# Optimization experiments

Measured on AMD Instinct MI355X. Metric: run time of the kernel, lower is better.

## Reference

```python
"""YOCO-style hybrid decoder trunk: gated DeltaNet layers, then differential-attention layers sharing one K/V.

Layers [0, DEPTH//2) use gated DeltaNet linear attention (chunked). Each has a combined q/k/v/z/beta/alpha
projection, a causal depthwise conv on q/k/v, L2-normalised q/k, per-head decay and a gated per-head RMSNorm.
The residual stream after the last DeltaNet layer (including its MLP) is projected once to a shared K/V.
Layers [DEPTH//2, DEPTH) use causal NoPE differential attention on that K/V, each with its own query
projection, lambda and sub-LN. Every layer ends with a squared-ReLU MLP. Each sub-layer is post-normalised:
x <- LayerNorm(alpha*x + f(x)).

Input x: (BATCH, SEQ, D_MODEL) float32. Output: (BATCH, SEQ, D_MODEL).
"""
import math
import jax, jax.numpy as jnp
from jax import lax

D_MODEL = 2048
BATCH = 8
SEQ = 4096
DEPTH = 4

N_A_LAYERS = DEPTH // 2
N_B_LAYERS = DEPTH - N_A_LAYERS
GDN_HEADS = 16
GDN_DK = 128
GDN_DV = 128
GDN_QK_WIDTH = GDN_HEADS * GDN_DK
GDN_V_WIDTH = GDN_HEADS * GDN_DV
GDN_CONV_CH = 2 * GDN_QK_WIDTH + GDN_V_WIDTH
GDN_PROJ = GDN_CONV_CH + GDN_V_WIDTH + 2 * GDN_HEADS
CONV_WIDTH = 4
CHUNK = 64
GDN_EPS = 1e-6
DIFF_HEADS = 16
DIFF_DK = D_MODEL // DIFF_HEADS // 2
DIFF_DV = 2 * DIFF_DK
DIFF_Q_WIDTH = 2 * DIFF_HEADS * DIFF_DK
DIFF_V_WIDTH = DIFF_HEADS * DIFF_DV
Q_BLOCK = 128
SUBLN_EPS = 1e-5
D_FF = 4 * D_MODEL
ALPHA = (2 * DEPTH) ** 0.25
BETA = (8 * DEPTH) ** -0.25
LN_EPS = 1e-5


def layer_norm(x, g, b):
    xf = x.astype(jnp.float32)
    mu = jnp.mean(xf, axis=-1, keepdims=True)
    var = jnp.mean(jnp.square(xf - mu), axis=-1, keepdims=True)
    return ((xf - mu) * lax.rsqrt(var + LN_EPS) * g + b).astype(x.dtype)


def rms_norm(x, w, eps):
    xf = x.astype(jnp.float32)
    return (xf * lax.rsqrt(jnp.mean(jnp.square(xf), axis=-1, keepdims=True) + eps) * w).astype(x.dtype)


def l2_normalize(x):
    xf = x.astype(jnp.float32)
    return xf * lax.rsqrt(jnp.sum(jnp.square(xf), axis=-1, keepdims=True) + GDN_EPS)


def causal_conv_silu(u, w):
    S = u.shape[1]
    K = w.shape[0]
    up = jnp.pad(u, ((0, 0), (K - 1, 0), (0, 0)))
    y = up[:, 0:S] * w[0]
    for j in range(1, K):
        y = y + up[:, j:j + S] * w[j]
    return jax.nn.silu(y)


def gated_delta_rule_chunked(q, k, v, g, beta):
    """q,k: [B,H,S,dk] (unit-norm k, scaled q); v: [B,H,S,dv]; g (log decay), beta: [B,H,S].
    Recurrence S_t = exp(g_t) S_{t-1} (I - beta_t k_t k_t^T) + beta_t k_t v_t^T, o_t = S_t^T q_t."""
    B, H, S, dk = q.shape
    dv = v.shape[-1]
    N = S // CHUNK
    q = q.reshape(B, H, N, CHUNK, dk)
    k = k.reshape(B, H, N, CHUNK, dk)
    v = v.reshape(B, H, N, CHUNK, dv)
    beta = beta.reshape(B, H, N, CHUNK)
    g = jnp.cumsum(g.reshape(B, H, N, CHUNK), axis=-1)
    causal = jnp.tril(jnp.ones((CHUNK, CHUNK), dtype=bool))
    strict = jnp.tril(jnp.ones((CHUNK, CHUNK), dtype=bool), k=-1)
    decay = jnp.exp(jnp.where(causal, g[..., :, None] - g[..., None, :], -jnp.inf))
    k_beta = k * beta[..., None]
    lower = jnp.where(strict, jnp.einsum('bhnid,bhnjd->bhnij', k_beta, k) * decay, 0.0)
    tri = lower + jnp.eye(CHUNK, dtype=lower.dtype)
    rhs = jnp.concatenate([v * beta[..., None], k_beta * jnp.exp(g)[..., None]], axis=-1)
    sol = lax.linalg.triangular_solve(tri, rhs, left_side=True, lower=True, unit_diagonal=True)
    u, w = sol[..., :dv], sol[..., dv:]
    attn_intra = jnp.einsum('bhnid,bhnjd->bhnij', q, k) * decay

    def step(state, inp):
        q_n, k_n, u_n, w_n, g_n, a_n = inp
        v_new = u_n - jnp.einsum('bhck,bhkv->bhcv', w_n, state)
        o = (jnp.einsum('bhck,bhkv->bhcv', q_n * jnp.exp(g_n)[..., None], state)
             + jnp.einsum('bhij,bhjv->bhiv', a_n, v_new))
        g_last = g_n[..., -1]
        state = (state * jnp.exp(g_last)[..., None, None]
                 + jnp.einsum('bhck,bhcv->bhkv', k_n * jnp.exp(g_last[..., None] - g_n)[..., None], v_new))
        return state, o

    to_front = lambda t: jnp.moveaxis(t, 2, 0)
    xs = (to_front(q), to_front(k), to_front(u), to_front(w), to_front(g), to_front(attn_intra))
    state0 = jnp.zeros((B, H, dk, dv), jnp.float32)
    _, o = lax.scan(step, state0, xs)
    return jnp.moveaxis(o, 0, 2).reshape(B, H, S, dv)


def gated_deltanet(x, w_in, conv_w, a_log, dt_bias, norm_w, w_out):
    B, S, _ = x.shape
    p = x @ w_in
    qkv = causal_conv_silu(p[..., :GDN_CONV_CH], conv_w)
    z = p[..., GDN_CONV_CH:GDN_CONV_CH + GDN_V_WIDTH]
    b = p[..., GDN_CONV_CH + GDN_V_WIDTH:GDN_CONV_CH + GDN_V_WIDTH + GDN_HEADS]
    a = p[..., GDN_CONV_CH + GDN_V_WIDTH + GDN_HEADS:]
    q = l2_normalize(qkv[..., :GDN_QK_WIDTH].reshape(B, S, GDN_HEADS, GDN_DK)) * (GDN_DK ** -0.5)
    k = l2_normalize(qkv[..., GDN_QK_WIDTH:2 * GDN_QK_WIDTH].reshape(B, S, GDN_HEADS, GDN_DK))
    v = qkv[..., 2 * GDN_QK_WIDTH:].reshape(B, S, GDN_HEADS, GDN_DV).astype(jnp.float32)
    beta = jax.nn.sigmoid(b.astype(jnp.float32))
    g = -jnp.exp(a_log.astype(jnp.float32)) * jax.nn.softplus(a.astype(jnp.float32) + dt_bias.astype(jnp.float32))
    tr = lambda t: jnp.swapaxes(t, 1, 2)
    o = gated_delta_rule_chunked(tr(q), tr(k), tr(v), tr(g), tr(beta))
    o = jnp.swapaxes(o, 1, 2).astype(x.dtype)
    o = rms_norm(o, norm_w, GDN_EPS) * jax.nn.silu(z.reshape(B, S, GDN_HEADS, GDN_DV))
    return o.reshape(B, S, GDN_V_WIDTH) @ w_out


def shared_kv(x, w_kv):
    B, S, _ = x.shape
    kv = x @ w_kv
    k = kv[..., :DIFF_Q_WIDTH].reshape(B, S, DIFF_HEADS, 2, DIFF_DK).transpose(0, 2, 3, 1, 4)
    v = kv[..., DIFF_Q_WIDTH:].reshape(B, S, DIFF_HEADS, DIFF_DV).transpose(0, 2, 1, 3)
    return k, v


def diff_attention(x, w_q, lam_params, subln_w, w_o, k_sh, v_sh, lambda_init):
    B, S, _ = x.shape
    nb = S // Q_BLOCK
    q = (x @ w_q).reshape(B, S, DIFF_HEADS, 2, DIFF_DK).transpose(0, 2, 3, 1, 4)
    qb = q.reshape(B, DIFF_HEADS, 2, nb, Q_BLOCK, DIFF_DK).transpose(3, 0, 1, 2, 4, 5)
    lp = lam_params.astype(jnp.float32)
    lam = jnp.exp(jnp.sum(lp[0] * lp[1])) - jnp.exp(jnp.sum(lp[2] * lp[3])) + lambda_init
    k_pos = jnp.arange(S)
    scale = DIFF_DK ** -0.5

    def block(args):
        q_i, i = args
        s = jnp.einsum('bhcqd,bhckd->bhcqk', q_i, k_sh).astype(jnp.float32) * scale
        q_pos = i * Q_BLOCK + jnp.arange(Q_BLOCK)
        s = jnp.where(k_pos[None, :] <= q_pos[:, None], s, -jnp.inf)
        p = jax.nn.softmax(s, axis=-1)
        attn = p[:, :, 0] - lam * p[:, :, 1]
        return jnp.einsum('bhqk,bhkv->bhqv', attn.astype(v_sh.dtype), v_sh)

    o = lax.map(block, (qb, jnp.arange(nb)))
    o = o.transpose(1, 2, 0, 3, 4).reshape(B, DIFF_HEADS, S, DIFF_DV)
    o = rms_norm(o, subln_w, SUBLN_EPS) * (1.0 - lambda_init)
    return o.transpose(0, 2, 1, 3).reshape(B, S, DIFF_V_WIDTH) @ w_o


def sq_relu_mlp(x, w_up, w_down):
    return jnp.square(jax.nn.relu(x @ w_up)) @ w_down


def setup_inputs(seed: int = 0) -> dict:
    key = jax.random.key(seed)
    ks = jax.random.split(key, 16)
    nrm = lambda k, shape, scale: jax.random.normal(k, shape, jnp.float32) * scale
    x = nrm(ks[0], (BATCH, SEQ, D_MODEL), 1.0)
    gdn_w_in = nrm(ks[1], (N_A_LAYERS, D_MODEL, GDN_PROJ), D_MODEL ** -0.5)
    gdn_conv_w = nrm(ks[2], (N_A_LAYERS, CONV_WIDTH, GDN_CONV_CH), CONV_WIDTH ** -0.5)
    gdn_a_log = jnp.log(jax.random.uniform(ks[3], (N_A_LAYERS, GDN_HEADS), jnp.float32, 1.0, 16.0))
    dt = jnp.exp(jax.random.uniform(ks[4], (N_A_LAYERS, GDN_HEADS), jnp.float32, math.log(1e-3), math.log(1e-1)))
    gdn_dt_bias = dt + jnp.log(-jnp.expm1(-dt))
    gdn_norm_w = 1.0 + nrm(ks[5], (N_A_LAYERS, GDN_DV), 0.02)
    gdn_w_out = nrm(ks[6], (N_A_LAYERS, GDN_V_WIDTH, D_MODEL), GDN_V_WIDTH ** -0.5 * BETA)
    diff_w_q = nrm(ks[7], (N_B_LAYERS, D_MODEL, DIFF_Q_WIDTH), D_MODEL ** -0.5)
    diff_lambda = nrm(ks[8], (N_B_LAYERS, 4, DIFF_DK), 0.1)
    diff_subln_w = 1.0 + nrm(ks[9], (N_B_LAYERS, DIFF_DV), 0.02)
    diff_w_o = nrm(ks[10], (N_B_LAYERS, DIFF_V_WIDTH, D_MODEL), DIFF_V_WIDTH ** -0.5 * BETA)
    shared_w_kv = nrm(ks[11], (D_MODEL, DIFF_Q_WIDTH + DIFF_V_WIDTH), D_MODEL ** -0.5)
    mlp_w_up = nrm(ks[12], (DEPTH, D_MODEL, D_FF), D_MODEL ** -0.5)
    mlp_w_down = nrm(ks[13], (DEPTH, D_FF, D_MODEL), D_FF ** -0.5 * BETA)
    ln_g = 1.0 + nrm(ks[14], (DEPTH, 2, D_MODEL), 0.02)
    ln_b = nrm(ks[15], (DEPTH, 2, D_MODEL), 0.02)
    return {"x": x, "gdn_w_in": gdn_w_in, "gdn_conv_w": gdn_conv_w, "gdn_a_log": gdn_a_log,
            "gdn_dt_bias": gdn_dt_bias, "gdn_norm_w": gdn_norm_w, "gdn_w_out": gdn_w_out,
            "diff_w_q": diff_w_q, "diff_lambda": diff_lambda, "diff_subln_w": diff_subln_w,
            "diff_w_o": diff_w_o, "shared_w_kv": shared_w_kv, "mlp_w_up": mlp_w_up,
            "mlp_w_down": mlp_w_down, "ln_g": ln_g, "ln_b": ln_b}


def reference(x, gdn_w_in, gdn_conv_w, gdn_a_log, gdn_dt_bias, gdn_norm_w, gdn_w_out,
              diff_w_q, diff_lambda, diff_subln_w, diff_w_o, shared_w_kv, mlp_w_up,
              mlp_w_down, ln_g, ln_b):
    k_sh = None
    v_sh = None
    for l in range(DEPTH):
        if l < N_A_LAYERS:
            h = gated_deltanet(x, gdn_w_in[l], gdn_conv_w[l], gdn_a_log[l], gdn_dt_bias[l],
                               gdn_norm_w[l], gdn_w_out[l])
        else:
            j = l - N_A_LAYERS
            lambda_init = 0.8 - 0.6 * math.exp(-0.3 * l)
            h = diff_attention(x, diff_w_q[j], diff_lambda[j], diff_subln_w[j], diff_w_o[j],
                               k_sh, v_sh, lambda_init)
        x = layer_norm(ALPHA * x + h, ln_g[l, 0], ln_b[l, 0])
        x = layer_norm(ALPHA * x + sq_relu_mlp(x, mlp_w_up[l], mlp_w_down[l]), ln_g[l, 1], ln_b[l, 1])
        if l == N_A_LAYERS - 1:
            k_sh, v_sh = shared_kv(x, shared_w_kv)
    return x
```

## Files before the change

### kernel.hip

```cpp
#include <hip/hip_runtime.h>
#include <hip/hip_bf16.h>
#include <cstdio>
#include <cstdint>
#include <cmath>

namespace pg8 {
#define PG8_LAS __attribute__((address_space(3)))
typedef unsigned short bf16_t;
typedef short bf16x8 __attribute__((ext_vector_type(8)));
typedef float f32x4 __attribute__((ext_vector_type(4)));
typedef unsigned u32x4 __attribute__((ext_vector_type(4)));
#define PG8_GAS __attribute__((address_space(1)))
#ifndef PG8_STORE_SC1
#define PG8_STORE_SC1 0
#endif
constexpr int BM = 256, BK = 64, HALF = 128, HTB = HALF * BK * 2  , STAGE_BYTES = 8 * HTB, NXCD = 8, WGM = 8;

__host__ __device__ __forceinline__ int lds_byte(int r, int c) { const int st = (r >> 4) * 2 + (c >> 5), rr = r & 15, cc = c & 31, ob = rr * 64 + cc * 2; return st * 1024 + (ob ^ (((ob >> 9) & 1) << 5)); }
__host__ __device__ __forceinline__ void stage_rc(int b, int& R, int& C) { const int st = b / 1024, sb = b % 1024, swz = sb ^ (((sb >> 9) & 1) << 5); R = (st >> 1) * 16 + swz / 64; C = (st & 1) * 32 + (swz % 64) / 2; }
__host__ __device__ __forceinline__ int perm32(int rho) { const int n = rho >> 4, i = rho & 15; return 8 * (i >> 2) + 4 * n + (i & 3); }

struct Unit { int pm, pn; };
struct Gemm { const bf16_t* A; const bf16_t* Bt; int M, N, K, lda; };

// ... 377 lines not shown
      for(int k=0;k<4;++k){ const unsigned ua=a[k],ub=bq[k];
        d[2*k]=__uint_as_float(ua<<16)-P.lam*__uint_as_float(ub<<16); d[2*k+1]=__uint_as_float(ua&0xffff0000u)-P.lam*__uint_as_float(ub&0xffff0000u); }
      float s=0.f;
      #pragma unroll
      for(int k=0;k<8;++k)s+=d[k]*d[k];
      s+=__shfl_xor(s,1);s+=__shfl_xor(s,2);s+=__shfl_xor(s,4);s+=__shfl_xor(s,8);
      const float rs=P.post*__builtin_amdgcn_rsqf(s*(1.f/128.f)+1e-5f);
      u32x4 w; w[0]=cvtpk_s(d[0]*rs*wa[0],d[1]*rs*wa[1]); w[1]=cvtpk_s(d[2]*rs*wa[2],d[3]*rs*wa[3]); w[2]=cvtpk_s(d[4]*rs*wb[0],d[5]*rs*wb[1]); w[3]=cvtpk_s(d[6]*rs*wb[2],d[7]*rs*wb[3]);
      *(__attribute__((address_space(1))) u32x4*)(Ow+(long)row*DM+ch*8)=w; } }
  asm volatile("s_waitcnt lgkmcnt(0)\n\ts_barrier":::"memory");
  if(ATTN_PRIO&&wid>=4)__builtin_amdgcn_s_setprio(0);
  #undef DMA_K
  #undef DMA_V
  #undef CMASK
  #undef START
  #undef RESC
  #undef ROT
}
constexpr int ATTN_LDS_BYTES=LDS_BYTES;
template<int THRL=8> __device__ __forceinline__ void phase(char*lds,const Params&P,int grid,int block){
  const int vcu=(grid%8==0)?(block%8)*(grid/8)+block/8:block;
  for(int v=vcu;v<256;v+=grid){ const int bh=v>>1,p=v&1;
    for(int i=0;i<16;++i){ const int s=2*(i>>1)+p; const int qb=(i&1)?31-s:s; unit<THRL>(bh>>4,bh&15,qb,P,lds); } }
}
#undef SBAR
#undef WAIT_BAR
}
constexpr int NWAVES = 8;
#ifndef MK_PER_PHASE
#define MK_PER_PHASE 0
#endif

constexpr int BATCH = 8, SEQ = 4096, DMODEL = 2048, MROWS = BATCH * SEQ, DFF = 8192, NHEADS = 16, HD = 128;
constexpr int GDN_PROJ = 8224, GDN_MAIN = 8192, CONVC = 6144, NCG = MROWS / 64;
constexpr float ALPHA_RES = 1.6817928305074292f;
constexpr float LN_EPS = 1e-5f, GDN_EPS = 1e-6f, SUBLN_EPS = 1e-5f;
constexpr int N_PHASES = 39;

constexpr size_t MiB = 1u << 20;
constexpr size_t WS_CTL = 0, CTL_ZERO_BYTES = 1 * MiB;
constexpr size_t WS_ONES = 1 * MiB, WS_ZEROS = WS_ONES + 8192, WS_MU = WS_ONES + 65536, WS_RSTD = WS_MU + 131072;
constexpr size_t WS_BETA = 2 * MiB, WS_G = 4 * MiB;
constexpr size_t WS_HALO = 9 * MiB;
constexpr size_t WS_WA = 27 * MiB, WS_WB = 60 * MiB;
constexpr size_t WS_ATTN = 27 * MiB;
constexpr size_t WS_XB = 92 * MiB;
constexpr size_t WS_Y = 220 * MiB;
constexpr size_t WS_R1 = 476 * MiB;
constexpr size_t WS_END = 988 * MiB;
constexpr size_t QTR = 128 * MiB;
constexpr int CW_TMO = 0;
constexpr int CW_BAR = 4096;

constexpr int RING_OFF = 0, RING_BYTES = 131072;
constexpr int LDSCTL_OFF = RING_BYTES, MISC_OFF = LDSCTL_OFF + 320;
constexpr int LDS_BYTES = 147456;
static_assert(MISC_OFF + 128 <= LDS_BYTES, "LDS map");

#define GAS __attribute__((address_space(1)))
#define LAS __attribute__((address_space(3)))
typedef unsigned short bf16;
typedef unsigned v4u __attribute__((ext_vector_type(4)));
typedef unsigned v2u __attribute__((ext_vector_type(2)));
typedef float f32x4 __attribute__((ext_vector_type(4)));
typedef float f32x16 __attribute__((ext_vector_type(16)));
typedef short bf16x8 __attribute__((ext_vector_type(8)));
typedef GAS unsigned gu32;
typedef GAS unsigned long long gu64;
#define RLX_AGENT __ATOMIC_RELAXED, __HIP_MEMORY_SCOPE_AGENT
#define LDS_WAIT() asm volatile("s_waitcnt lgkmcnt(0)" ::: "memory")
#define VM_WAIT() asm volatile("s_waitcnt vmcnt(0)" ::: "memory")
#define WG_BAR() asm volatile("s_waitcnt lgkmcnt(0)\n\ts_barrier" ::: "memory")
typedef float f32x2_t_ __attribute__((ext_vector_type(2))); typedef __bf16 bf16x2_t_ __attribute__((ext_vector_type(2)));
__device__ __forceinline__ unsigned pk2(float lo, float hi) { f32x2_t_ v = {lo, hi}; bf16x2_t_ b = __builtin_convertvector(v, bf16x2_t_); return __builtin_bit_cast(unsigned, b); }
__device__ __forceinline__ unsigned f2bf(float f) { return pk2(f, 0.f) & 0xffffu; }
__device__ __forceinline__ float bflo(unsigned w) { return __builtin_bit_cast(float, w << 16); }
__device__ __forceinline__ float bfhi(unsigned w) { return __builtin_bit_cast(float, w & 0xffff0000u); }
__device__ __forceinline__ float bf2f(bf16 h) { return __builtin_bit_cast(float, (unsigned)h << 16); }
__device__ __forceinline__ float fast_exp(float x) { return __builtin_amdgcn_exp2f(x * 1.4426950408889634f); }
__device__ __forceinline__ float silu_f(float x) { return x * __builtin_amdgcn_rcpf(1.f + __expf(-x)); }

#define XB_TMO      128
#define XB_XCNT(j)  (256  + 64 * (j))
#define XB_XSUB(j)  (1280 + 64 * (j))
#define XB_XGEN(j)  (2304 + 64 * (j))
#define XB_TOP      3328
#define XB_TOPGEN   3392
#define XCD_BAR_WORDS 3456
#define XB_SPIN_CAP (1u << 18)

__device__ __forceinline__ unsigned xb_ld(unsigned* p)              { return __hip_atomic_load(p, __ATOMIC_RELAXED, __HIP_MEMORY_SCOPE_AGENT); }
__device__ __forceinline__ unsigned xb_add(unsigned* p, unsigned v) { return __hip_atomic_fetch_add(p, v, __ATOMIC_RELAXED, __HIP_MEMORY_SCOPE_AGENT); }
__device__ __forceinline__ unsigned xb_xcc_id() { return (unsigned)__builtin_amdgcn_s_getreg((3 << 11) | 20) & 0xFu; }
#define XB_SPIN(cond, bar) do { unsigned _sp = 0; while (cond) { __builtin_amdgcn_s_sleep(1); \
    if ((++_sp & 255u) == 0u) { if (xb_ld(&(bar)[XB_TMO])) break; if (_sp > XB_SPIN_CAP) { atomicAdd(&(bar)[XB_TMO], 1u); break; } } } } while (0)

struct XcdBarrier {
    unsigned* bar; unsigned x;
    volatile LAS unsigned* st;
};
__device__ __forceinline__ XcdBarrier xcd_barrier_post(unsigned* bar, volatile LAS unsigned* st) {
    XcdBarrier b; b.bar = bar; b.x = xb_xcc_id(); b.st = st;
    if (threadIdx.x == 0) (void)xb_add(&bar[XB_XCNT(b.x)], 1u);
    return b;
}
__device__ __forceinline__ void xcd_barrier_complete(unsigned* bar, unsigned x, unsigned& nloc, unsigned& nx) {
    const unsigned G = gridDim.x * gridDim.y * gridDim.z;
    unsigned sum, cnt, mine, sp = 0u;
    for (;;) {
// ... 250 lines not shown
                    for (int k = 0; k < 8; ++k) { const int tk = 32 * th + 8 * q + k; v[k] = bf2f(Ks[tk * G2_TS + dk]) * __expf(gl - gcs[tk]); }
                    v4u w; w.x = pk2(v[0], v[1]); w.y = pk2(v[2], v[3]); w.z = pk2(v[4], v[5]); w.w = pk2(v[6], v[7]); if (!(PROBE_G2_NOSCAT && palt)) *(GAS v4u*)(dst + 8 * q) = w; else asm volatile("" :: "v"(w)); } }
        }
        __syncthreads();
        if (!((G2_SKIP & 1) && palt)) {
            const int nl = lane & 15, q = lane >> 4; const bool isK = wid >= 4;
            float rsc[16];
#pragma unroll
            for (int b = 0; b < 4; ++b)
#pragma unroll
                for (int r = 0; r < 4; ++r) { const int row = 16 * b + 4 * q + r; rsc[4 * b + r] = isK ? bts[row] * __expf(gcs[row]) : bts[row]; }
            bf16x4 Tq[4], Aq[6];
#pragma unroll
            for (int b = 0; b < 4; ++b) Tq[b] = *(const LAS bf16x4*)(Tb + b * 256 + nl * 16 + 4 * q);
            Aq[0] = *(const LAS bf16x4*)(An + (16 + nl) * G2_ANS + 4 * q);
            Aq[1] = *(const LAS bf16x4*)(An + (32 + nl) * G2_ANS + 4 * q);      Aq[2] = *(const LAS bf16x4*)(An + (32 + nl) * G2_ANS + 16 + 4 * q);
            Aq[3] = *(const LAS bf16x4*)(An + (48 + nl) * G2_ANS + 4 * q);      Aq[4] = *(const LAS bf16x4*)(An + (48 + nl) * G2_ANS + 16 + 4 * q);   Aq[5] = *(const LAS bf16x4*)(An + (48 + nl) * G2_ANS + 32 + 4 * q);
#pragma unroll
            for (int t = 0; t < 2; ++t) {
                const int cc = 32 * (wid & 3) + 16 * t + nl;
                const LAS bf16* src = (isK ? Ks : Vs) + cc;
                f32x4 R[4];
#pragma unroll
                for (int b = 0; b < 4; ++b)
#pragma unroll
                    for (int r = 0; r < 4; ++r) R[b][r] = rsc[4 * b + r] * bf2f(src[(16 * b + 4 * q + r) * G2_TS]);
                const f32x4 z4 = {0.f, 0.f, 0.f, 0.f};
                const f32x4 y0 = MFMA16K16(Tq[0], pack4(R[0]), z4); const bf16x4 y0b = pack4(y0);
                f32x4 c1 = MFMA16K16(Aq[0], y0b, R[1]);
                const f32x4 y1 = MFMA16K16(Tq[1], pack4(c1), z4); const bf16x4 y1b = pack4(y1);
                f32x4 c2 = MFMA16K16(Aq[1], y0b, R[2]); c2 = MFMA16K16(Aq[2], y1b, c2);
                const f32x4 y2 = MFMA16K16(Tq[2], pack4(c2), z4); const bf16x4 y2b = pack4(y2);
                f32x4 c3 = MFMA16K16(Aq[3], y0b, R[3]); c3 = MFMA16K16(Aq[4], y1b, c3); c3 = MFMA16K16(Aq[5], y2b, c3);
                const f32x4 y3 = MFMA16K16(Tq[3], pack4(c3), z4); const bf16x4 y3b = pack4(y3);
                if (!isK) {
                    LAS bf16* dst = Us + cc * G2_US + 4 * q;
                    *(LAS bf16x4*)(dst) = y0b; *(LAS bf16x4*)(dst + 16) = y1b; *(LAS bf16x4*)(dst + 32) = y2b; *(LAS bf16x4*)(dst + 48) = y3b;
                } else {
#pragma unroll
                    for (int r = 0; r < 4; ++r) { Ws[(4 * q + r) * G2_TS + cc] = (bf16)y0b[r]; Ws[(16 + 4 * q + r) * G2_TS + cc] = (bf16)y1b[r]; Ws[(32 + 4 * q + r) * G2_TS + cc] = (bf16)y2b[r]; Ws[(48 + 4 * q + r) * G2_TS + cc] = (bf16)y3b[r]; }
                }
            }
        }
        __syncthreads();
#pragma unroll
        for (int k = 0; k < 2; ++k) { const int pc = tid + 512 * k, dv = pc >> 3, c8 = pc & 7;
            const v2u lo = *(const LAS v2u*)(Us + dv * G2_US + 8 * c8), hi2 = *(const LAS v2u*)(Us + dv * G2_US + 8 * c8 + 4);
            *(GAS v4u*)G2_ST((row0 + (dv & 63)) * GDN_MAIN + 4096 + h * HD + (dv >> 6) * 64 + 8 * c8) = (v4u){lo.x, lo.y, hi2.x, hi2.y}; }
#pragma unroll
        for (int k = 0; k < 2; ++k) { const int ch = tid + 512 * k, i = ch >> 4, c8 = ch & 15; *(GAS v4u*)((palt ? palt + (((row0 + i) * DMODEL + h * HD + 8 * c8) & 0x7ffffffull) : wbuf + (row0 + i) * DMODEL + h * HD + 8 * c8)) = *(const LAS v4u*)(Ws + i * G2_TS + 8 * c8); }
    }
#undef G2_ST
#undef G2_LOAD_RAW
}

constexpr int G3_STS = 136, G3_VTS = 72;
constexpr int G3_ST = 0, G3_VT = G3_ST + 64 * G3_STS * 2, G3_OT = G3_VT + 64 * G3_VTS * 2, G3_WT = G3_OT + 64 * G3_VTS * 2, G3_QT = G3_WT + 64 * G3_STS * 2, G3_KT = G3_QT + 64 * G3_STS * 2,
              G3_PT = G3_KT + 128 * G3_VTS * 2, G3_UT = G3_PT + 64 * G3_VTS * 2, G3_END = G3_UT + 64 * G3_VTS * 2;
static_assert(G3_END <= RING_BYTES, "G3 LDS");
__device__ __forceinline__ void gdn_scan_phase(LAS unsigned char* lds, bf16* p_, const bf16* wbuf_, const bf16* attn_, const float* g_, int vcu, int G, bf16* oalt_ = nullptr) {
    GAS bf16* const p = (GAS bf16*)p_; const GAS bf16* const wbuf = (const GAS bf16*)wbuf_; const GAS bf16* const attn = (const GAS bf16*)attn_; const GAS float* const g = (const GAS float*)g_; GAS bf16* const oalt = (GAS bf16*)oalt_;
    int tid_ = threadIdx.x; asm volatile("" : "+v"(tid_));
    const int tid = tid_, lane = tid & 63, wid = __builtin_amdgcn_readfirstlane(tid >> 6), r32 = lane & 31, hi = lane >> 5;
    const int role = wid >> 2, a = (wid >> 1) & 1, bb = wid & 1, r = wid >> 1;
    LAS bf16* ST = (LAS bf16*)(lds + G3_ST); LAS bf16* VT = (LAS bf16*)(lds + G3_VT); LAS bf16* OT = (LAS bf16*)(lds + G3_OT);
    LAS bf16* WT = (LAS bf16*)(lds + G3_WT); LAS bf16* QT = (LAS bf16*)(lds + G3_QT); LAS bf16* KT = (LAS bf16*)(lds + G3_KT); LAS bf16* PT = (LAS bf16*)(lds + G3_PT); LAS bf16* UT = (LAS bf16*)(lds + G3_UT);
    for (int unit = vcu; unit < BATCH * NHEADS * 2; unit += G) {
        const int bh = unit >> 1, e = unit & 1, b = bh >> 4, h = bh & 15;
        for (int i = tid; i < G3_VT / 4; i += NWAVES * 64) ((LAS unsigned*)lds)[i] = 0u;
        f32x16 Sacc = {};
        const int r16a = tid >> 4, c16 = tid & 15, r8 = tid >> 3, c8 = tid & 7;
        const GAS bf16* gW = wbuf + (size_t)r16a * DMODEL + h * HD + 8 * c16;
        const GAS bf16* gQ = p + (size_t)r16a * GDN_MAIN + h * HD + 8 * c16;
        const GAS bf16* gK = p + (size_t)r16a * GDN_MAIN + 2048 + h * HD + 8 * c16;
        const GAS bf16* gP = attn + (size_t)r8 * 64 + 8 * c8;
        const GAS bf16* gU = p + (size_t)r8 * GDN_MAIN + 4096 + h * HD + e * 64 + 8 * c8;
        LAS bf16* sW = WT + r16a * G3_STS + 8 * c16; LAS bf16* sQ = QT + r16a * G3_STS + 8 * c16;
        LAS bf16* sK = KT + (2 * r16a + (c16 >> 3)) * G3_VTS + 8 * (c16 & 7);
        LAS bf16* sP = PT + r8 * G3_VTS + 8 * c8; LAS bf16* sU = UT + r8 * G3_VTS + 8 * c8;
        GAS bf16* oRow = (oalt ? oalt : p + 4096) + h * HD + e * 64; const size_t oPitch = oalt ? DMODEL : GDN_MAIN;
        const LAS bf16* aRd = (role == 0 ? WT : QT) + (32 * a + r32) * G3_STS + 8 * hi;
        const LAS bf16* sRd = ST + (32 * bb + r32) * G3_STS + 8 * hi; const LAS bf16* vRd = VT + (32 * bb + r32) * G3_VTS + 8 * hi;
        const LAS bf16* uRd = UT + (32 * bb + r32) * G3_VTS + 32 * a + 4 * hi; const LAS bf16* pRd = PT + (32 * a + r32) * G3_VTS + 8 * hi; const LAS bf16* kRd = KT + (32 * r + r32) * G3_VTS + 8 * hi;
        LAS bf16* vWr = VT + (32 * bb + r32) * G3_VTS + 32 * a + 4 * hi; LAS bf16* sWr = ST + (32 * bb + r32) * G3_STS + 32 * r + 4 * hi;
        v4u gw0, gw1, gq0, gq1, gk0, gk1, gp0, gu0; float dd;
#define G3_LOAD(nn) do { const size_t row0_ = (size_t)b * SEQ + (size_t)(nn) * 64; \
            gw0 = *(const GAS v4u*)(gW + row0_ * DMODEL); gw1 = *(const GAS v4u*)(gW + (row0_ + 32) * DMODEL); \
            gq0 = *(const GAS v4u*)(gQ + row0_ * GDN_MAIN); gq1 = *(const GAS v4u*)(gQ + (row0_ + 32) * GDN_MAIN); \
            gk0 = *(const GAS v4u*)(gK + row0_ * GDN_MAIN); gk1 = *(const GAS v4u*)(gK + (row0_ + 32) * GDN_MAIN); \
            gp0 = *(const GAS v4u*)(gP + ((size_t)(b * 64 + (nn)) * 16 + h) * 4096); gu0 = *(const GAS v4u*)(gU + row0_ * GDN_MAIN); \
            dd = __expf(g[(row0_ + 63) * 16 + h]); } while (0)
        G3_LOAD(0);
        __syncthreads();
#pragma unroll 1
        for (int n = 0; n < 64; ++n) {
            const size_t row0_ = (size_t)b * SEQ + (size_t)n * 64; const int nn = (n + 1 < 64) ? n + 1 : n;
            *(LAS v4u*)(sW) = gw0; *(LAS v4u*)(sW + 32 * G3_STS) = gw1; *(LAS v4u*)(sQ) = gq0; *(LAS v4u*)(sQ + 32 * G3_STS) = gq1;
            *(LAS v4u*)(sK) = gk0; *(LAS v4u*)(sK + 64 * G3_VTS) = gk1; *(LAS v4u*)(sP) = gp0; *(LAS v4u*)(sU) = gu0;
            const float dcur = dd;
            WG_BAR();
            G3_LOAD(nn);
            f32x16 acc_ = {};
#pragma unroll
            for (int s = 0; s < 8; ++s) acc_ = MFMA32(*(const LAS bf16x8*)(aRd + 16 * s), *(const LAS bf16x8*)(sRd + 16 * s), acc_);
            if (role == 0) {
#pragma unroll
// ... 107 lines not shown
#define REP_P0 1
#endif
#ifndef REP_G1
#define REP_G1 1
#endif
#ifndef REP_G2
#define REP_G2 1
#endif
#ifndef REP_G3
#define REP_G3 1
#endif
#ifndef REP_G4
#define REP_G4 1
#endif
#ifndef REP_G5
#define REP_G5 1
#endif
#ifndef REP_G6
#define REP_G6 1
#endif
#ifndef REP_G7
#define REP_G7 1
#endif
#ifndef REP_G8
#define REP_G8 1
#endif
#ifndef REP_G9
#define REP_G9 1
#endif
#ifndef REP_D1
#define REP_D1 1
#endif
#ifndef REP_D2
#define REP_D2 1
#endif
#ifndef REP_D3
#define REP_D3 1
#endif
#ifndef REP_D4
#define REP_D4 1
#endif
#ifndef REP_D5
#define REP_D5 1
#endif
#ifndef REP_D6U
#define REP_D6U 1
#endif
#ifndef REP_D6D
#define REP_D6D 1
#endif
#ifndef REP_D7
#define REP_D7 1
#endif
#ifndef REP_BA
#define REP_BA 1
#endif
#ifndef PROBE_NOSTORE
#define PROBE_NOSTORE 0
#endif
struct Args { const float* in[16]; float* out; unsigned char* ws; int ph_lo, ph_hi; };
__global__ void __launch_bounds__(NWAVES * 64, 2) yoco_fwd(Args args) {
    extern __shared__ __attribute__((aligned(16))) unsigned char lds_raw[];
    LAS unsigned char* lds = (LAS unsigned char*)lds_raw;
    volatile LAS unsigned* MISC = (volatile LAS unsigned*)(lds + MISC_OFF);
    const int tid = threadIdx.x, lane = tid & 63, wave = __builtin_amdgcn_readfirstlane(tid >> 6);
    const int G = gridDim.x, bx = blockIdx.x, vcu = (G % 8 == 0) ? (bx % 8) * (G / 8) + bx / 8 : bx;
    const int gw = vcu * NWAVES + wave, NGW = G * NWAVES, gtid = vcu * NWAVES * 64 + tid, NGT = G * NWAVES * 64;
    const float* ln_g = args.in[14]; const float* ln_b = args.in[15];
    for (int u = tid; u < (LDS_BYTES - LDSCTL_OFF) / 4; u += NWAVES * 64) ((LAS unsigned*)(lds + LDSCTL_OFF))[u] = 0u;
    __syncthreads();
    XcdBarrier bar; bar.bar = (unsigned*)(args.ws + WS_CTL) + CW_BAR; bar.x = 0; bar.st = nullptr;
    if (!MK_PER_PHASE) bar = xcd_barrier_post((unsigned*)(args.ws + WS_CTL) + CW_BAR, MISC + 8);
    const int lo = args.ph_lo, hi = args.ph_hi;
#define IN(k) (lo <= (k) && (k) < hi)
#define FRESH_LANE() int ln_ = lane; asm volatile("" : "+v"(ln_)); unsigned char* ws_ = args.ws; asm volatile("" : "+s"(ws_)); int gw_ = gw, vcu_ = vcu, bx_ = bx; asm volatile("" : "+s"(gw_), "+s"(vcu_), "+s"(bx_))
#define x_in         (args.in[0])
#define gdn_w_in     (args.in[1])
#define gdn_conv_w   (args.in[2])
#define gdn_a_log    (args.in[3])
#define gdn_dt_bias  (args.in[4])
#define gdn_norm_w   (args.in[5])
#define gdn_w_out    (args.in[6])
#define diff_w_q     (args.in[7])
#define diff_lambda  (args.in[8])
#define diff_subln_w (args.in[9])
#define diff_w_o     (args.in[10])
#define shared_w_kv  (args.in[11])
#define mlp_w_up     (args.in[12])
#define mlp_w_down   (args.in[13])
#define beta  ((float*)(ws_ + WS_BETA))
#define gdec  ((float*)(ws_ + WS_G))
#define halo  ((bf16*)(ws_ + WS_HALO))
#define WA    ((bf16*)(ws_ + WS_WA))
#define WB    ((bf16*)(ws_ + WS_WB))
#define attnb ((bf16*)(ws_ + WS_ATTN))
#define XB    ((bf16*)(ws_ + WS_XB))
#define HB    ((bf16*)(ws_ + WS_Y))
#define WBUF  ((bf16*)(ws_ + WS_Y + QTR))
#define R1    ((bf16*)(ws_ + WS_R1))
#define Kb    (R1)
#define Vb    (R1 + QTR / 2)
#define Qb    (R1 + 2 * (QTR / 2))
#define HID   (Qb)
#define SEAM(k) do { if (!MK_PER_PHASE && (k) + 1 < hi) xcd_barrier(bar); } while (0)

    for (int rep_ = 0; rep_ < REP_P0; ++rep_) if (EN_P0 && IN(0)) { FRESH_LANE();
        for (int m = gw_; m < MROWS; m += NGW) row_to_bf16(x_in + (size_t)m * DMODEL, XB + (size_t)m * DMODEL, ln_);
        convert_w(lds, gw_, NGW, wave, ln_, gdn_w_in, DMODEL, GDN_PROJ, 0, GDN_PROJ, WA, 0);
        SEAM(0);
    }
    for (int l = 0; l < 2; ++l) {
        const int pb = 1 + 9 * l;
        for (int rep_ = 0; rep_ < REP_G1; ++rep_) if (EN_G1 && IN(pb + 0)) { FRESH_LANE();
            pg8::Gemm g{XB, WA, MROWS, GDN_MAIN, DMODEL, DMODEL}; pg8::StaticOrder S; S.init(MROWS, GDN_MAIN, G, bx_);
            pg8::EpiStore<0> E{R1, GDN_MAIN, 0, 0, -1, 1.f, halo};
            pg8::gemm_phase<pg8::EpiStore<0>, pg8::StaticOrder, PG8_ALIGN, PG8_SP2>(lds + RING_OFF, g, S, E);
            { int ln2_ = lane; asm volatile("" : "+v"(ln2_));
              for (int rb_ = 0; rb_ < REP_BA; ++rb_) ba_proj(XB, WA, gdn_a_log + l * 16, gdn_dt_bias + l * 16, beta, gdec, gw_, NGW, ln2_); }
            SEAM(pb + 0);
        }
        for (int rep_ = 0; rep_ < REP_G2; ++rep_) if (EN_G2 && IN(pb + 1)) { FRESH_LANE(); gdn_chunk_phase(lds, R1, halo, beta, gdec, WBUF, attnb, gdn_conv_w + (size_t)l * 4 * CONVC, vcu_, G, (rep_ + 1 < REP_G2) ? (bf16*)args.out : nullptr); SEAM(pb + 1); }
        for (int rep_ = 0; rep_ < REP_G3; ++rep_) if (EN_G3 && IN(pb + 2)) { FRESH_LANE(); gdn_scan_phase(lds, R1, WBUF, attnb, gdec, vcu_, G, (rep_ + 1 < REP_G3) ? (bf16*)args.out : nullptr); SEAM(pb + 2); }
        for (int rep_ = 0; rep_ < REP_G4; ++rep_) if (EN_G4 && IN(pb + 3)) { FRESH_LANE();
            gdn_gate_phase(R1, gdn_norm_w + l * HD, gw_, NGW, ln_, (rep_ + 1 < REP_G4) ? (bf16*)args.out : nullptr);
            convert_w(lds, gw_, NGW, wave, ln_, gdn_w_out + (size_t)l * DMODEL * DMODEL, DMODEL, DMODEL, 0, DMODEL, WA, 0);
            convert_w(lds, gw_, NGW, wave, ln_, mlp_w_up + (size_t)l * DMODEL * DFF, DMODEL, DFF, 0, DFF, WB, 0);
            SEAM(pb + 3);
        }
        for (int rep_ = 0; rep_ < REP_G5; ++rep_) if (EN_G5 && IN(pb + 4)) { FRESH_LANE();
            pg8::Gemm g{R1 + 4096, WA, MROWS, DMODEL, DMODEL, GDN_MAIN}; pg8::StaticOrder S; S.init(MROWS, DMODEL, G, bx_);
            pg8::EpiStore<0> E{(rep_ + 1 < REP_G5) ? (bf16*)args.out : HB, DMODEL, 0, 0, -1, 1.f, nullptr};
            pg8::gemm_phase<pg8::EpiStore<0>, pg8::StaticOrder, PG8_ALIGN, PG8_SP2>(lds + RING_OFF, g, S, E);
            SEAM(pb + 4);
        }
        const float* g1 = ln_g + (size_t)(l * 2) * DMODEL; const float* b1 = ln_b + (size_t)(l * 2) * DMODEL;
        for (int rep_ = 0; rep_ < REP_G6; ++rep_) if (EN_G6 && IN(pb + 5)) { FRESH_LANE();
            ln_pass_b(XB, HB, g1, b1, XB, nullptr, ALPHA_RES, gw_, NGW, ln_);
            convert_w(lds, gw_, NGW, wave, ln_, mlp_w_down + (size_t)l * DFF * DMODEL, DFF, DMODEL, 0, DMODEL, WA, 0);
            SEAM(pb + 5);
        }
        for (int rep_ = 0; rep_ < REP_G7; ++rep_) if (EN_G7 && IN(pb + 6)) { FRESH_LANE();
            pg8::Gemm g{XB, WB, MROWS, DFF, DMODEL, DMODEL}; pg8::StaticOrder S; S.init(MROWS, DFF, G, bx_);
            pg8::EpiStore<1> E{R1, DFF, 0, 0, -1, 1.f, nullptr};
            pg8::gemm_phase<pg8::EpiStore<1>, pg8::StaticOrder, PG8_ALIGN, PG8_SP2>(lds + RING_OFF, g, S, E);
            SEAM(pb + 6);
        }
        for (int rep_ = 0; rep_ < REP_G8; ++rep_) if (EN_G8 && IN(pb + 7)) { FRESH_LANE();
            pg8::Gemm g{R1, WA, MROWS, DMODEL, DFF, DFF}; pg8::StaticOrder S; S.init(MROWS, DMODEL, G, bx_);
            pg8::EpiStore<0> E{(rep_ + 1 < REP_G8) ? (bf16*)args.out : HB, DMODEL, 0, 0, -1, 1.f, nullptr};
            pg8::gemm_phase<pg8::EpiStore<0>, pg8::StaticOrder, PG8_ALIGN, PG8_SP2>(lds + RING_OFF, g, S, E);
            SEAM(pb + 7);
        }
        for (int rep_ = 0; rep_ < REP_G9; ++rep_) if (EN_G9 && IN(pb + 8)) { FRESH_LANE();
            const float* g2 = ln_g + (size_t)(l * 2 + 1) * DMODEL; const float* b2 = ln_b + (size_t)(l * 2 + 1) * DMODEL;
            ln_pass_b(XB, HB, g2, b2, XB, nullptr, ALPHA_RES, gw_, NGW, ln_);
            if (l == 0) convert_w(lds, gw_, NGW, wave, ln_, gdn_w_in + (size_t)DMODEL * GDN_PROJ, DMODEL, GDN_PROJ, 0, GDN_PROJ, WA, 0);
            else { convert_w(lds, gw_, NGW, wave, ln_, shared_w_kv, DMODEL, 2 * DMODEL, 0, 2 * DMODEL, WA, 0);
                   convert_w(lds, gw_, NGW, wave, ln_, diff_w_q, DMODEL, DMODEL, 0, DMODEL, WA, 2 * DMODEL); }
            SEAM(pb + 8);
        }
    }
    for (int j = 0; j < 2; ++j) {
        const int pb = 19 + 10 * j, L = 2 + j;
        for (int rep_ = 0; rep_ < REP_D1; ++rep_) if (EN_D1 && IN(pb + 0)) { FRESH_LANE();
            const int N = (j == 0) ? 3 * DMODEL : DMODEL;
            pg8::Gemm g{XB, WA, MROWS, N, DMODEL, DMODEL}; pg8::StaticOrder S; S.init(MROWS, N, G, bx_);
            pg8::EpiStore<0> E{(j == 0) ? Kb : Qb, DMODEL, (j == 0) ? DMODEL : 0, QTR / 2, (j == 0) ? 2 : 0, dattn::C2, nullptr};
            pg8::gemm_phase<pg8::EpiStore<0>, pg8::StaticOrder, PG8_ALIGN, PG8_SP2>(lds + RING_OFF, g, S, E);
            SEAM(pb + 0);
        }
        for (int rep_ = 0; rep_ < REP_D2; ++rep_) if (EN_D2 && IN(pb + 1)) { FRESH_LANE();
            const float lambda_init = 0.8f - 0.6f * expf(-0.3f * (float)L);
            const float* lp = diff_lambda + (size_t)j * 256;
            const float e1 = wave_sum(lp[ln_] * lp[64 + ln_]), e2 = wave_sum(lp[128 + ln_] * lp[192 + ln_]);
// ... 73 lines not shown
```

Baseline: 15.11 ms.

## Split GDN chunk phase into two independent 4-wave groups with LDS barriers

Adds a new chunk-phase variant in which the 512-thread block is split into two 256-thread groups. Each group processes its own (chunk, head) unit in a private LDS region and synchronises with a counter-based group barrier instead of block-wide __syncthreads. Raw inputs for the next unit are register-prefetched, so loads overlap with compute. The LDS control block is moved to the end of LDS to make room for the two group regions. The aim is to cut block-wide barrier stalls and latency in this phase, at the cost of higher register pressure and spin-wait overhead.

```diff
diff --git a/kernel.hip b/kernel.hip
--- a/kernel.hip
+++ b/kernel.hip
@@ -453,9 +453,10 @@
 constexpr int CW_TMO = 0;
 constexpr int CW_BAR = 4096;
 
+constexpr int LDS_BYTES_C = 147456;
 constexpr int RING_OFF = 0, RING_BYTES = 131072;
-constexpr int LDSCTL_OFF = RING_BYTES, MISC_OFF = LDSCTL_OFF + 320;
-constexpr int LDS_BYTES = 147456;
+constexpr int LDSCTL_OFF = LDS_BYTES_C - 512, MISC_OFF = LDSCTL_OFF + 320;
+constexpr int LDS_BYTES = LDS_BYTES_C;
 static_assert(MISC_OFF + 128 <= LDS_BYTES, "LDS map");
 
 #define GAS __attribute__((address_space(1)))
@@ -812,6 +813,182 @@
     }
 #undef G2_ST
 #undef G2_LOAD_RAW
+}
+
+constexpr int H2_AD = 0, H2_GC = 4096, H2_BT = 4352, H2_AN = 4608, H2_TB = H2_AN + 64 * G2_ANS * 2, H2_Q = H2_TB + 2048, H2_K = H2_Q + 64 * G2_TS * 2, H2_V = H2_K + 64 * G2_TS * 2, H2_GSZ = H2_V + 64 * G2_TS * 2;
+static_assert(2 * H2_GSZ <= LDSCTL_OFF && H2_GSZ % 16 == 0, "G2 (two groups) LDS");
+__device__ __forceinline__ void grp_bar(LAS unsigned* cnt, unsigned& tgt, int lane) {
+    asm volatile("s_waitcnt lgkmcnt(0)" ::: "memory");
+    if (lane == 0) __hip_atomic_fetch_add(cnt, 1u, __ATOMIC_RELAXED, __HIP_MEMORY_SCOPE_WORKGROUP);
+    tgt += 4u;
+    while (*(volatile LAS unsigned*)cnt < tgt) __builtin_amdgcn_s_sleep(1);
+    asm volatile("" ::: "memory");
+}
+__device__ __forceinline__ void gdn_chunk_phase2(LAS unsigned char* lds, bf16* p_, const bf16* halo_, const float* beta_, float* g_, bf16* wbuf_, bf16* attn_, const float* conv_w_, int vcu, int G, bf16* palt_ = nullptr) {
+#define G2_ST(off) ((palt ? palt + ((size_t)(off) & 0x7ffffffull) : p + (size_t)(off)))
+    int tid_ = threadIdx.x; asm volatile("" : "+v"(tid_));
+    const int tid0 = tid_;
+    GAS bf16* const p = (GAS bf16*)p_; const GAS bf16* const halo = (const GAS bf16*)halo_; const GAS float* const beta = (const GAS float*)beta_; GAS float* const g = (GAS float*)g_;
+    GAS bf16* const wbuf = (GAS bf16*)wbuf_; GAS bf16* const attn = (GAS bf16*)attn_; const GAS float* const conv_w = (const GAS float*)conv_w_; GAS bf16* const palt = (GAS bf16*)palt_;
+    const int grp = __builtin_amdgcn_readfirstlane(tid0 >> 8);
+    LAS unsigned* cnt = (LAS unsigned*)(lds + LDSCTL_OFF + 128 + 64 * grp);
+    __syncthreads(); if (tid0 == 0) { *(LAS unsigned*)(lds + LDSCTL_OFF + 128) = 0u; *(LAS unsigned*)(lds + LDSCTL_OFF + 192) = 0u; } __syncthreads();
+    unsigned tgt = 0u;
+    LAS unsigned char* gb = lds + grp * H2_GSZ;
+    LAS bf16* Qs = (LAS bf16*)(gb + H2_Q); LAS bf16* Ks = (LAS bf16*)(gb + H2_K); LAS bf16* Vs = (LAS bf16*)(gb + H2_V);
+    LAS float* Ad = (LAS float*)(gb + H2_AD); LAS float* gcs = (LAS float*)(gb + H2_GC); LAS float* bts = (LAS float*)(gb + H2_BT);
+    LAS bf16* An = (LAS bf16*)(gb + H2_AN); LAS bf16* Tb = (LAS bf16*)(gb + H2_TB);
+    asm volatile("" : "+v"(Qs), "+v"(Ks), "+v"(Vs), "+v"(Ad), "+v"(gcs), "+v"(bts), "+v"(An), "+v"(Tb));
+    v4u rawv[3][7]; float gpre = 0.f, bpre = 0.f;
+#define H2_LOAD_RAW(uu, LN, W4) do { const int cg_ = (uu) >> 4, h_ = (uu) & 15, n_ = cg_ & 63; const size_t r0_ = (size_t)cg_ * 64; const int cgp_l = (LN) & 15, tA_l = 16 * (W4) + 4 * ((LN) >> 4); \
+        _Pragma("unroll") for (int X = 0; X < 3; ++X) { const int col_ = X * 2048 + h_ * HD + 8 * cgp_l; \
+            _Pragma("unroll") for (int rr = 0; rr < 7; ++rr) { const int rel = tA_l - 3 + rr; v4u v = {0u, 0u, 0u, 0u}; \
+                if (rel >= 0) v = *(const GAS v4u*)(p + (r0_ + rel) * GDN_MAIN + col_); \
+                else if (n_ > 0) v = *(const GAS v4u*)(halo + ((size_t)(cg_ - 1) * 3 + (rel + 3)) * CONVC + col_); \
+                rawv[X][rr] = v; } } \
+        if ((W4) == 0) { gpre = g[(r0_ + (LN)) * 16 + h_]; bpre = beta[(r0_ + (LN)) * 16 + h_]; } } while (0)
+    const int u0 = 2 * vcu + grp, ustep = 2 * G;
+    if (u0 < NCG * NHEADS) H2_LOAD_RAW(u0, (tid0 & 63), __builtin_amdgcn_readfirstlane((tid0 >> 6) & 3));
+    for (int u = u0; u < NCG * NHEADS; u += ustep) {
+        const int cg = u >> 4, h = u & 15; const size_t row0 = (size_t)cg * 64;
+        int tl_ = tid0; asm volatile("" : "+v"(tl_));
+        const int tid = tl_, lane = tid & 63, w4 = __builtin_amdgcn_readfirstlane((tid >> 6) & 3), gt = tid & 255, r32 = lane & 31, hi = lane >> 5;
+        {
+            const int cgp = lane & 15, sub = lane >> 4, tA = 16 * w4 + 4 * sub;
+#pragma unroll
+            for (int X = 0; X < 3; ++X) {
+                const int col = X * 2048 + h * HD + 8 * cgp;
+                asm volatile("" : "+v"(rawv[X][0]), "+v"(rawv[X][1]), "+v"(rawv[X][2]), "+v"(rawv[X][3]), "+v"(rawv[X][4]), "+v"(rawv[X][5]), "+v"(rawv[X][6]));
+                float wj[4][8];
+#pragma unroll
+                for (int j = 0; j < 4; ++j) { const f32x4 wa = *(const GAS f32x4*)(conv_w + (size_t)j * CONVC + col), wb = *(const GAS f32x4*)(conv_w + (size_t)j * CONVC + col + 4);
+#pragma unroll
+                    for (int c = 0; c < 4; ++c) { wj[j][c] = wa[c]; wj[j][4 + c] = wb[c]; } }
+                float o[4][8];
+#pragma unroll
+                for (int t = 0; t < 4; ++t)
+#pragma unroll
+                    for (int c = 0; c < 8; ++c) o[t][c] = 0.f;
+#pragma unroll
+                for (int rr = 0; rr < 7; ++rr) { const v4u v = rawv[X][rr]; const float rw[8] = {bflo(v.x), bfhi(v.x), bflo(v.y), bfhi(v.y), bflo(v.z), bfhi(v.z), bflo(v.w), bfhi(v.w)};
+#pragma unroll
+                    for (int t = 0; t < 4; ++t) { const int j = rr - t; if (j >= 0 && j < 4) {
+#pragma unroll
+                            for (int c = 0; c < 8; ++c) o[t][c] += wj[j][c] * rw[c]; } } }
+                LAS bf16* T = X == 0 ? Qs : (X == 1 ? Ks : Vs);
+#pragma unroll
+                for (int t = 0; t < 4; ++t) { float s = 0.f;
+#pragma unroll
+                    for (int c = 0; c < 8; ++c) { o[t][c] = silu_f(o[t][c]); s += o[t][c] * o[t][c]; }
+                    if (X < 2) { s = sum16(s); const float f = (X == 0 ? 0.08838834764831845f : 1.f) * __builtin_amdgcn_rsqf(s + GDN_EPS);
+#pragma unroll
+                        for (int c = 0; c < 8; ++c) o[t][c] *= f; }
+                    v4u w0; w0.x = pk2(o[t][0], o[t][1]); w0.y = pk2(o[t][2], o[t][3]); w0.z = pk2(o[t][4], o[t][5]); w0.w = pk2(o[t][6], o[t][7]);
+                    *(LAS v4u*)(T + (tA + t) * G2_TS + 8 * cgp) = w0; }
+                asm volatile("" ::: "memory");
+            }
+            if (w4 == 0) {
+                float gv = gpre;
+#pragma unroll
+                for (int o_ = 1; o_ < 64; o_ <<= 1) { const float t = __shfl_up(gv, o_); if (lane >= o_) gv += t; }
+                gcs[lane] = gv; bts[lane] = bpre; if (!palt) g[(row0 + lane) * 16 + h] = gv;
+            }
+        }
+        grp_bar(cnt, tgt, lane);
+        if (u + ustep < NCG * NHEADS) H2_LOAD_RAW(u + ustep, lane, w4);
+        {
+            const int rb = w4 >> 1, cb = w4 & 1; const int j = 32 * cb + r32; const float gj = gcs[j];
+            GAS bf16* at = palt ? palt + (((size_t)u * 4096 + 0x4000000ull) & 0x7ffffffull) : attn + (size_t)u * 4096;
+#pragma unroll
+            for (int pass = 0; pass < 2; ++pass) {
+                f32x16 acc = {};
+                if (!(rb == 0 && cb == 1)) {
+                    const LAS bf16* Ar = (pass == 0 ? Ks : Qs) + (32 * rb + r32) * G2_TS + 8 * hi; const LAS bf16* Br = Ks + (32 * cb + r32) * G2_TS + 8 * hi;
+#pragma unroll
+                    for (int s = 0; s < 8; ++s) acc = MFMA32(*(const LAS bf16x8*)(Ar + 16 * s), *(const LAS bf16x8*)(Br + 16 * s), acc);
+                }
+#pragma unroll
+                for (int r = 0; r < 16; ++r) { const int i = 32 * rb + (r & 3) + 8 * (r >> 2) + 4 * hi; const float gi = gcs[i];
+                    if (pass == 0) { const float d = (i > j) ? __expf(gi - gj) : 0.f; const float a = (i > j) ? bts[i] * acc[r] * d : 0.f; An[i * G2_ANS + j] = (bf16)f2bf(-a);
+                        if ((i >> 4) == (j >> 4)) Ad[(i >> 4) * 256 + (i & 15) * 16 + (j & 15)] = a; }
+                    else { const float d = (i >= j) ? __expf(gi - gj) : 0.f; at[i * 64 + j] = (bf16)f2bf((i >= j) ? acc[r] * d : 0.f); } }
+            }
+        }
+        grp_bar(cnt, tgt, lane);
+        if (w4 == 0) {
+            const int b = lane >> 4, c = lane & 15; float t[16];
+            const LAS float* Ab = Ad + b * 256;
+#pragma unroll
+            for (int i = 0; i < 16; ++i) {
+                float ti = (i == c) ? 1.f : 0.f;
+#pragma unroll
+                for (int j4 = 0; j4 < (i + 3) / 4; ++j4) { const f32x4 a = *(const LAS f32x4*)(Ab + i * 16 + 4 * j4);
+#pragma unroll
+                    for (int k = 0; k < 4; ++k) if (4 * j4 + k < i) ti -= a[k] * t[4 * j4 + k]; }
+                t[i] = ti;
+            }
+#pragma unroll
+            for (int i = 0; i < 16; ++i) Tb[b * 256 + i * 16 + c] = (bf16)f2bf(t[i]);
+        } else {
+            const int tt = gt - 64;
+            for (int pc = tt; pc < 1024; pc += 192) { const int i = pc >> 4, cgp = pc & 15; const float e = __expf(gcs[i]); const v4u v = *(const LAS v4u*)(Qs + i * G2_TS + 8 * cgp); v4u w;
+                w.x = pk2(bflo(v.x) * e, bfhi(v.x) * e); w.y = pk2(bflo(v.y) * e, bfhi(v.y) * e); w.z = pk2(bflo(v.z) * e, bfhi(v.z) * e); w.w = pk2(bflo(v.w) * e, bfhi(v.w) * e);
+                *(GAS v4u*)G2_ST((row0 + i) * GDN_MAIN + h * HD + 8 * cgp) = w; }
+            const float gl = gcs[63];
+            for (int task = tt; task < 256; task += 192) { const int dk = task & 127, th = task >> 7;
+                GAS bf16* dst = G2_ST((row0 + (dk >> 1)) * GDN_MAIN + 2048 + h * HD + (dk & 1) * 64 + 32 * th);
+#pragma unroll
+                for (int q = 0; q < 4; ++q) { float v[8];
+#pragma unroll
+                    for (int k = 0; k < 8; ++k) { const int tk = 32 * th + 8 * q + k; v[k] = bf2f(Ks[tk * G2_TS + dk]) * __expf(gl - gcs[tk]); }
+                    v4u w; w.x = pk2(v[0], v[1]); w.y = pk2(v[2], v[3]); w.z = pk2(v[4], v[5]); w.w = pk2(v[6], v[7]); *(GAS v4u*)(dst + 8 * q) = w; } }
+        }
+        grp_bar(cnt, tgt, lane);
+        {
+            const int nl = lane & 15, q = lane >> 4; const bool isK = w4 >= 2;
+            float rsc[16];
+#pragma unroll
+            for (int b = 0; b < 4; ++b)
+#pragma unroll
+                for (int r = 0; r < 4; ++r) { const int row = 16 * b + 4 * q + r; rsc[4 * b + r] = isK ? bts[row] * __expf(gcs[row]) : bts[row]; }
+            bf16x4 Tq[4], Aq[6];
+#pragma unroll
+            for (int b = 0; b < 4; ++b) Tq[b] = *(const LAS bf16x4*)(Tb + b * 256 + nl * 16 + 4 * q);
+            Aq[0] = *(const LAS bf16x4*)(An + (16 + nl) * G2_ANS + 4 * q);
+            Aq[1] = *(const LAS bf16x4*)(An + (32 + nl) * G2_ANS + 4 * q);      Aq[2] = *(const LAS bf16x4*)(An + (32 + nl) * G2_ANS + 16 + 4 * q);
+            Aq[3] = *(const LAS bf16x4*)(An + (48 + nl) * G2_ANS + 4 * q);      Aq[4] = *(const LAS bf16x4*)(An + (48 + nl) * G2_ANS + 16 + 4 * q);   Aq[5] = *(const LAS bf16x4*)(An + (48 + nl) * G2_ANS + 32 + 4 * q);
+#pragma unroll
+            for (int t = 0; t < 4; ++t) {
+                const int cc = 64 * (w4 & 1) + 16 * t + nl;
+                const LAS bf16* src = (isK ? Ks : Vs) + cc;
+                f32x4 R[4];
+#pragma unroll
+                for (int b = 0; b < 4; ++b)
+#pragma unroll
+                    for (int r = 0; r < 4; ++r) R[b][r] = rsc[4 * b + r] * bf2f(src[(16 * b + 4 * q + r) * G2_TS]);
+                const f32x4 z4 = {0.f, 0.f, 0.f, 0.f};
+                const f32x4 y0 = MFMA16K16(Tq[0], pack4(R[0]), z4); const bf16x4 y0b = pack4(y0);
+                f32x4 c1 = MFMA16K16(Aq[0], y0b, R[1]);
+                const f32x4 y1 = MFMA16K16(Tq[1], pack4(c1), z4); const bf16x4 y1b = pack4(y1);
+                f32x4 c2 = MFMA16K16(Aq[1], y0b, R[2]); c2 = MFMA16K16(Aq[2], y1b, c2);
+                const f32x4 y2 = MFMA16K16(Tq[2], pack4(c2), z4); const bf16x4 y2b = pack4(y2);
+                f32x4 c3 = MFMA16K16(Aq[3], y0b, R[3]); c3 = MFMA16K16(Aq[4], y1b, c3); c3 = MFMA16K16(Aq[5], y2b, c3);
+                const f32x4 y3 = MFMA16K16(Tq[3], pack4(c3), z4); const bf16x4 y3b = pack4(y3);
+                if (!isK) {
+                    GAS bf16* dst = G2_ST((row0 + (cc & 63)) * GDN_MAIN + 4096 + h * HD + (cc >> 6) * 64 + 4 * q);
+                    *(GAS bf16x4*)(dst) = y0b; *(GAS bf16x4*)(dst + 16) = y1b; *(GAS bf16x4*)(dst + 32) = y2b; *(GAS bf16x4*)(dst + 48) = y3b;
+                } else {
+                    GAS bf16* dst = palt ? palt + (((row0 + 4 * q) * DMODEL + h * HD + cc) & 0x7ffffffull) : wbuf + (row0 + 4 * q) * DMODEL + h * HD + cc;
+#pragma unroll
+                    for (int r = 0; r < 4; ++r) { dst[(size_t)r * DMODEL] = (bf16)y0b[r]; dst[(size_t)(16 + r) * DMODEL] = (bf16)y1b[r]; dst[(size_t)(32 + r) * DMODEL] = (bf16)y2b[r]; dst[(size_t)(48 + r) * DMODEL] = (bf16)y3b[r]; }
+                }
+            }
+        }
+        grp_bar(cnt, tgt, lane);
+    }
+#undef H2_LOAD_RAW
+#undef G2_ST
+    __syncthreads();
 }
 
 constexpr int G3_STS = 136, G3_VTS = 72;
@@ -1025,6 +1202,14 @@
 #ifndef REP_D7
 #define REP_D7 1
 #endif
+#ifndef G2_VER
+#define G2_VER 2
+#endif
+#if G2_VER == 2
+#define G2_FN gdn_chunk_phase2
+#else
+#define G2_FN gdn_chunk_phase
+#endif
 #ifndef REP_BA
 #define REP_BA 1
 #endif
@@ -1092,7 +1277,7 @@
               for (int rb_ = 0; rb_ < REP_BA; ++rb_) ba_proj(XB, WA, gdn_a_log + l * 16, gdn_dt_bias + l * 16, beta, gdec, gw_, NGW, ln2_); }
             SEAM(pb + 0);
         }
-        for (int rep_ = 0; rep_ < REP_G2; ++rep_) if (EN_G2 && IN(pb + 1)) { FRESH_LANE(); gdn_chunk_phase(lds, R1, halo, beta, gdec, WBUF, attnb, gdn_conv_w + (size_t)l * 4 * CONVC, vcu_, G, (rep_ + 1 < REP_G2) ? (bf16*)args.out : nullptr); SEAM(pb + 1); }
+        for (int rep_ = 0; rep_ < REP_G2; ++rep_) if (EN_G2 && IN(pb + 1)) { FRESH_LANE(); G2_FN(lds, R1, halo, beta, gdec, WBUF, attnb, gdn_conv_w + (size_t)l * 4 * CONVC, vcu_, G, (rep_ + 1 < REP_G2) ? (bf16*)args.out : nullptr); SEAM(pb + 1); }
         for (int rep_ = 0; rep_ < REP_G3; ++rep_) if (EN_G3 && IN(pb + 2)) { FRESH_LANE(); gdn_scan_phase(lds, R1, WBUF, attnb, gdec, vcu_, G, (rep_ + 1 < REP_G3) ? (bf16*)args.out : nullptr); SEAM(pb + 2); }
         for (int rep_ = 0; rep_ < REP_G4; ++rep_) if (EN_G4 && IN(pb + 3)) { FRESH_LANE();
             gdn_gate_phase(R1, gdn_norm_w + l * HD, gw_, NGW, ln_, (rep_ + 1 < REP_G4) ? (bf16*)args.out : nullptr);
```

Result: no change. 15.07 ms (-0.3%).
